# Optimization experiments

Measured on AMD Instinct MI355X. Metric: run time of the kernel, lower is better.

Reference implementation:

```python
"""Hybrid decoder layer stack (Hymba-style parallel head groups).

Each layer:
  1. mixer sub-layer: h = x + W_out[ concat(yA, yB) ] on RMSNorm(x), where one combined
     input projection feeds two parallel head groups:
       A: short gated convolution  yA = B * conv3(C * v) * silu(gA)
       B: Griffin RG-LRU branch   yB = RGLRU(conv4(xb)) * silu(gB)
  2. memory cross-attention sub-layer: h = h + XAttn(RMSNorm(h), RMSNorm(mem)), 4 heads.
A final RMSNorm is applied after the stack.

Inputs:  x (BATCH, SEQ, D_MODEL), mem (BATCH, 256, D_MODEL), per-layer parameters stacked on a
leading DEPTH axis.
Output:  (BATCH, SEQ, D_MODEL).
"""
import jax, jax.numpy as jnp
from jax import lax
import numpy as np

D_MODEL = 2048
BATCH = 1
SEQ = 8192
DEPTH = 1

N_MEM = 256
WIDTH_A = D_MODEL
WIDTH_B = D_MODEL
MIX_WIDTH = WIDTH_A + WIDTH_B
HEAD_DIM = 128
N_HEADS_B = WIDTH_B // HEAD_DIM
CONV_WIDTH_A = 3
CONV_WIDTH_B = 4
LRU_C = 8.0
XATTN_HEADS = 4
XATTN_HEAD_DIM = D_MODEL // XATTN_HEADS
IN_COLS = 4 * WIDTH_A + 2 * WIDTH_B
RMS_EPS = 1e-6


def rms_norm(x, g):
    xf = x.astype(jnp.float32)
    y = xf * lax.rsqrt(jnp.mean(xf * xf, axis=-1, keepdims=True) + RMS_EPS)
    return (y * g.astype(jnp.float32)).astype(x.dtype)


def causal_depthwise_conv(u, w, b):
    k_width = w.shape[0]
    s = u.shape[1]
    up = jnp.pad(u, ((0, 0), (k_width - 1, 0), (0, 0)))
    y = b
    for k in range(k_width):
        y = y + up[:, k:k + s] * w[k]
    return y


def _lin_rec_combine(c1, c2):
    a1, b1 = c1
    a2, b2 = c2
    return a1 * a2, a2 * b1 + b2


def rg_lru(xc, w_r, b_r, w_i, b_i, lam):
    bsz, s, _ = xc.shape
    xh = xc.reshape(bsz, s, N_HEADS_B, HEAD_DIM)
    r_pre = jnp.einsum('bshi,hij->bshj', xh, w_r).reshape(bsz, s, WIDTH_B) + b_r
    i_pre = jnp.einsum('bshi,hij->bshj', xh, w_i).reshape(bsz, s, WIDTH_B) + b_i
    r = jax.nn.sigmoid(r_pre.astype(jnp.float32))
    i = jax.nn.sigmoid(i_pre.astype(jnp.float32))
    log_a = -LRU_C * r * jax.nn.softplus(-lam.astype(jnp.float32))
    a = jnp.exp(log_a)
    mult = jnp.sqrt(-jnp.expm1(2.0 * log_a))
    mult = mult.at[:, 0].set(1.0)
    u = mult * i * xc.astype(jnp.float32)
    _, h = lax.associative_scan(_lin_rec_combine, (a, u), axis=1)
    return h.astype(xc.dtype)


def memory_cross_attention(hn, mn, w_q, w_kv, w_o):
    bsz, s, _ = hn.shape
    m = mn.shape[1]
    q = (hn @ w_q).reshape(bsz, s, XATTN_HEADS, XATTN_HEAD_DIM)
    kv = mn @ w_kv
    k = kv[..., :D_MODEL].reshape(bsz, m, XATTN_HEADS, XATTN_HEAD_DIM)
    v = kv[..., D_MODEL:].reshape(bsz, m, XATTN_HEADS, XATTN_HEAD_DIM)
    scores = jnp.einsum('bshd,bmhd->bhsm', q, k).astype(jnp.float32) * (XATTN_HEAD_DIM ** -0.5)
    p = jax.nn.softmax(scores, axis=-1).astype(v.dtype)
    o = jnp.einsum('bhsm,bmhd->bshd', p, v).reshape(bsz, s, D_MODEL)
    return o @ w_o


def setup_inputs(seed: int = 0) -> dict:
    key = jax.random.key(seed)
    ks = jax.random.split(key, 24)
    f32 = jnp.float32
    nrm = lambda k, shape, scale: jax.random.normal(k, shape, f32) * scale
    a_base = jax.random.uniform(ks[10], (DEPTH, WIDTH_B), f32, 0.9, 0.999)
    return {
        "x": nrm(ks[0], (BATCH, SEQ, D_MODEL), 1.0),
        "mem": nrm(ks[1], (BATCH, N_MEM, D_MODEL), 1.0),
        "norm_mix_g": 1.0 + nrm(ks[2], (DEPTH, D_MODEL), 0.02),
        "w_in": nrm(ks[3], (DEPTH, D_MODEL, IN_COLS), D_MODEL ** -0.5),
        "conv_a_w": nrm(ks[4], (DEPTH, CONV_WIDTH_A, WIDTH_A), CONV_WIDTH_A ** -0.5),
        "conv_a_b": nrm(ks[5], (DEPTH, WIDTH_A), 0.01),
        "conv_b_w": nrm(ks[6], (DEPTH, CONV_WIDTH_B, WIDTH_B), CONV_WIDTH_B ** -0.5),
        "conv_b_b": nrm(ks[7], (DEPTH, WIDTH_B), 0.01),
        "w_rgate": nrm(ks[8], (DEPTH, N_HEADS_B, HEAD_DIM, HEAD_DIM), HEAD_DIM ** -0.5),
        "b_rgate": nrm(ks[9], (DEPTH, WIDTH_B), 0.01),
        "w_igate": nrm(ks[11], (DEPTH, N_HEADS_B, HEAD_DIM, HEAD_DIM), HEAD_DIM ** -0.5),
        "b_igate": nrm(ks[12], (DEPTH, WIDTH_B), 0.01),
        "lru_lambda": jnp.log(a_base) - jnp.log1p(-a_base),
        "w_out": nrm(ks[13], (DEPTH, MIX_WIDTH, D_MODEL), MIX_WIDTH ** -0.5),
        "norm_x_g": 1.0 + nrm(ks[14], (DEPTH, D_MODEL), 0.02),
        "norm_mem_g": 1.0 + nrm(ks[15], (DEPTH, D_MODEL), 0.02),
        "w_q": nrm(ks[16], (DEPTH, D_MODEL, D_MODEL), D_MODEL ** -0.5),
        "w_kv": nrm(ks[17], (DEPTH, D_MODEL, 2 * D_MODEL), D_MODEL ** -0.5),
        "w_o": nrm(ks[18], (DEPTH, D_MODEL, D_MODEL), D_MODEL ** -0.5),
        "norm_f_g": 1.0 + nrm(ks[19], (D_MODEL,), 0.02),
    }


def reference(x, mem, norm_mix_g, w_in, conv_a_w, conv_a_b, conv_b_w, conv_b_b,
              w_rgate, b_rgate, w_igate, b_igate, lru_lambda, w_out,
              norm_x_g, norm_mem_g, w_q, w_kv, w_o, norm_f_g):
    h = x
    for l in range(DEPTH):
        hn = rms_norm(h, norm_mix_g[l])
        proj = hn @ w_in[l]
        v_a, b_a, c_a, g_a, x_b, g_b = jnp.split(
            proj, np.cumsum([WIDTH_A] * 4 + [WIDTH_B])[:].tolist(), axis=-1)
        y_a = b_a * causal_depthwise_conv(c_a * v_a, conv_a_w[l], conv_a_b[l])
        y_a = y_a * jax.nn.silu(g_a)
        x_c = causal_depthwise_conv(x_b, conv_b_w[l], conv_b_b[l])
        y_b = rg_lru(x_c, w_rgate[l], b_rgate[l], w_igate[l], b_igate[l], lru_lambda[l])
        y_b = y_b * jax.nn.silu(g_b)
        h = h + jnp.concatenate([y_a, y_b], axis=-1) @ w_out[l]
        h = h + memory_cross_attention(rms_norm(h, norm_x_g[l]), rms_norm(mem, norm_mem_g[l]),
                                       w_q[l], w_kv[l], w_o[l])
    return rms_norm(h, norm_f_g)
```

## Files before the change

kernel.hip:

```cpp
#include <hip/hip_runtime.h>
#include <hip/hip_cooperative_groups.h>
#include <cstdio>
#include <cstdint>
namespace cg = cooperative_groups;

#ifndef MK_N_LAUNCHES
#define MK_N_LAUNCHES 1
#endif

namespace pg8 {
#define PG8_LAS __attribute__((address_space(3)))
typedef unsigned short bf16_t;
typedef short bf16x8 __attribute__((ext_vector_type(8)));
typedef float f32x4 __attribute__((ext_vector_type(4)));
typedef unsigned u32x4 __attribute__((ext_vector_type(4)));
constexpr int BM = 256, BK = 64, HALF = 128, HTB = HALF * BK * 2, STAGE_BYTES = 8 * HTB, NXCD = 8, WGM = 8;

__host__ __device__ __forceinline__ int lds_byte(int r, int c) { const int st = (r >> 4) * 2 + (c >> 5), rr = r & 15, cc = c & 31, ob = rr * 64 + cc * 2; return st * 1024 + (ob ^ (((ob >> 9) & 1) << 5)); }
__host__ __device__ __forceinline__ void stage_rc(int b, int& R, int& C) { const int st = b / 1024, sb = b % 1024, swz = sb ^ (((sb >> 9) & 1) << 5); R = (st >> 1) * 16 + swz / 64; C = (st & 1) * 32 + (swz % 64) / 2; }
__host__ __device__ __forceinline__ int perm32(int rho) { const int n = rho >> 4, i = rho & 15; return 8 * (i >> 2) + 4 * n + (i & 3); }

struct Unit { int pm, pn; };
struct Gemm { int lda, ldb, K; };

__device__ __forceinline__ unsigned cvt_pk_bf16(float lo, float hi) { unsigned r; asm volatile("v_cvt_pk_bf16_f32 %0, %1, %2" : "=v"(r) : "v"(lo), "v"(hi)); return r; }

struct SchedStd {
    const char* A; const char* B; size_t strideA, strideB;
    int nM, nN, nwg, G, c;
    __device__ __forceinline__ void init(const void* A_, int lda, const void* B_, int ldb, int M, int N, int G_, int c_) {
        A = (const char*)A_; B = (const char*)B_; strideA = (size_t)BM * lda * 2; strideB = (size_t)BM * ldb * 2; nM = M / BM; nN = N / BM; nwg = nM * nN; G = G_; c = c_; }
    __device__ __forceinline__ bool next(int i, Unit& u) const {
        const long L = (long)i * G + c; if (L >= nwg) return false;
        int wgid = (int)L; { const int q = nwg / NXCD, r = nwg % NXCD, xcd = wgid % NXCD, off = wgid / NXCD; wgid = (xcd < r ? xcd * (q + 1) : r * (q + 1) + (xcd - r) * q) + off; }
        const int nig = WGM * nN, gid = wgid / nig, fm = gid * WGM, gsz = (nM - fm) < WGM ? (nM - fm) : WGM;
        u.pm = fm + ((wgid % nig) % gsz); u.pn = (wgid % nig) / gsz; return true;
    }
    __device__ __forceinline__ const char* a_base(const Unit& u) const { return A + (size_t)u.pm * strideA; }
    __device__ __forceinline__ const char* b_base(const Unit& u) const { return B + (size_t)u.pn * strideB; }
};

template <class Epi, class Sched, bool ALIGN_EPI>
__device__ __forceinline__ void gemm_phase(PG8_LAS unsigned char* lds, const Gemm g, const Sched& S, const Epi& E) {
    const int tid = threadIdx.x, wid = __builtin_amdgcn_readfirstlane(tid >> 6), lane = tid & 63, wr = wid >> 2, wc = wid & 3, fr = lane & 15, fq = lane >> 4;
    const int K = g.K, nt = K / BK;
    unsigned voffA[2], voffB[2];
#pragma unroll
    for (int i = 0; i < 2; ++i) { int R, C; stage_rc(tid * 16 + i * 8192, R, C); const int Rb = Epi::PERM ? ((R & ~31) + perm32(R & 31)) : R;
        voffA[i] = (unsigned)(R * g.lda + C) * 2u; voffB[i] = (unsigned)(Rb * g.ldb + C) * 2u; }
    const size_t kstep = (size_t)(BK * 2);
    const size_t hA = (size_t)HALF * g.lda * 2, hB = (size_t)HALF * g.ldb * 2;
    const unsigned ldsw = (unsigned)wid * 1024u;
    const int aoff = lds_byte(wr * 64 + fr, fq * 8), boff = lds_byte(wc * 32 + fr, fq * 8);
#define PG8_SA(b, h) (((b) * 2 + (h)) * HTB)
#define PG8_SB(b, h) ((4 + (b) * 2 + (h)) * HTB)
#define PG8_STAGE(bufoff, gbase, voff) do { _Pragma("unroll") for (int _i = 0; _i < 2; ++_i) \
        __builtin_amdgcn_global_load_lds((const unsigned*)((const char*)(gbase) + (voff)[_i]), (PG8_LAS unsigned*)(lds + (bufoff) + ldsw + _i * 8192), 16, 0, 0); } while (0)
#define PG8_LDA(dst, b, h) do { _Pragma("unroll") for (int m = 0; m < 4; ++m) _Pragma("unroll") for (int k = 0; k < 2; ++k) dst[m][k] = *(const PG8_LAS bf16x8*)(lds + PG8_SA(b, h) + aoff + m * 2048 + k * 1024); } while (0)
#define PG8_LDB(dst, b, h) do { _Pragma("unroll") for (int n = 0; n < 2; ++n) _Pragma("unroll") for (int k = 0; k < 2; ++k) dst[n][k] = *(const PG8_LAS bf16x8*)(lds + PG8_SB(b, h) + boff + n * 2048 + k * 1024); } while (0)
#define PG8_MMA(ai, bj, At, Bt) do { __builtin_amdgcn_s_setprio(1); _Pragma("unroll") for (int m = 0; m < 4; ++m) _Pragma("unroll") for (int n = 0; n < 2; ++n) _Pragma("unroll") for (int k = 0; k < 2; ++k) \
        acc[ai][bj][m][n] = __builtin_amdgcn_mfma_f32_16x16x32_bf16(Bt[n][k], At[m][k], acc[ai][bj][m][n], 0, 0, 0); __builtin_amdgcn_s_setprio(0); } while (0)
// ... 67 lines not shown
}
}

constexpr int NWAVES = 8;
constexpr int SEQ = 8192, DM = 2048, NMEM = 256, INC = 12288, MIXW = 4096, NHB = 16, HD = 128, XH = 4, XHD = 512;
constexpr float RMS_EPS = 1e-6f;
constexpr int N_PHASES = 10;

constexpr size_t MiB = 1u << 20;
constexpr size_t WS_ROWSS = 0;
constexpr size_t WS_BAR = 65536;
constexpr size_t CTL_ZERO_BYTES = 131072;
constexpr size_t WS_WG = 1 * MiB;
constexpr size_t WS_MN = 2 * MiB;
constexpr size_t WS_KB = 3 * MiB;
constexpr size_t WS_VT = 4 * MiB;
constexpr size_t WS_AGG = 5 * MiB;
constexpr size_t WS_LP = 7 * MiB;
constexpr size_t WS_WOUT = 8 * MiB;
constexpr size_t WS_WQ = 24 * MiB;
constexpr size_t WS_WO = 32 * MiB;
constexpr size_t WS_WIN = 40 * MiB;
constexpr size_t WS_WKV = 88 * MiB;
constexpr size_t WS_XN = 104 * MiB;
constexpr size_t WS_YCAT = 40 * MiB;
constexpr size_t WS_PROJ = 136 * MiB;
constexpr size_t WS_H1B = 136 * MiB;
constexpr size_t WS_Q = 168 * MiB;
constexpr size_t WS_P = 200 * MiB;
constexpr size_t WS_O = 216 * MiB;
constexpr size_t WS_END = 328 * MiB;

constexpr int RING_BYTES = 131072;
constexpr int LDS_BYTES = 147456;

#define GAS __attribute__((address_space(1)))
#define LAS __attribute__((address_space(3)))
typedef unsigned short bf16;
typedef unsigned v4u __attribute__((ext_vector_type(4)));
typedef unsigned v2u __attribute__((ext_vector_type(2)));
typedef float f32x4 __attribute__((ext_vector_type(4)));
typedef float f32x2 __attribute__((ext_vector_type(2)));
typedef short bf16x8 __attribute__((ext_vector_type(8)));
#define LDS_WAIT() asm volatile("s_waitcnt lgkmcnt(0)" ::: "memory")

__device__ __forceinline__ unsigned pk2(float lo, float hi) { return pg8::cvt_pk_bf16(lo, hi); }
__device__ __forceinline__ float bflo(unsigned v) { return __builtin_bit_cast(float, v << 16); }
__device__ __forceinline__ float bfhi(unsigned v) { return __builtin_bit_cast(float, v & 0xffff0000u); }
__device__ __forceinline__ float wave_sum(float v) {
#pragma unroll
    for (int o = 1; o < 64; o <<= 1) v += __shfl_xor(v, o);
    return v;
}
__device__ __forceinline__ float sigmoidf_(float x) { return 1.0f / (1.0f + __expf(-x)); }


#define XB_TMO      128
#define XB_XCNT(j)  (256  + 64 * (j))
#define XB_XSUB(j)  (1280 + 64 * (j))
#define XB_XGEN(j)  (2304 + 64 * (j))
#define XB_TOP      3328
#define XB_TOPGEN   3392
#define XCD_BAR_WORDS 3456
#define XB_SPIN_CAP (1u << 18)
__device__ __forceinline__ unsigned xb_ld(unsigned* p)              { return __hip_atomic_load(p, __ATOMIC_RELAXED, __HIP_MEMORY_SCOPE_AGENT); }
__device__ __forceinline__ unsigned xb_add(unsigned* p, unsigned v) { return __hip_atomic_fetch_add(p, v, __ATOMIC_RELAXED, __HIP_MEMORY_SCOPE_AGENT); }
__device__ __forceinline__ unsigned xb_xcc_id() { return (unsigned)__builtin_amdgcn_s_getreg((3 << 11) | 20) & 0xFu; }
#define XB_SPIN(cond, bar) do { unsigned _sp = 0; while (cond) { __builtin_amdgcn_s_sleep(1); \
    if ((++_sp & 255u) == 0u) { if (xb_ld(&(bar)[XB_TMO])) break; if (_sp > XB_SPIN_CAP) { atomicAdd(&(bar)[XB_TMO], 1u); break; } } } } while (0)
struct XcdBarrier { unsigned* bar; unsigned x; volatile LAS unsigned* st; };
__device__ __forceinline__ XcdBarrier xcd_barrier_post(unsigned* bar, volatile LAS unsigned* st) {
    XcdBarrier b; b.bar = bar; b.x = xb_xcc_id(); b.st = st;
    if (threadIdx.x == 0) (void)xb_add(&bar[XB_XCNT(b.x)], 1u);
    return b;
}
__device__ __forceinline__ void xcd_barrier_complete(unsigned* bar, unsigned x, unsigned& nloc, unsigned& nx) {
    const unsigned G = gridDim.x * gridDim.y * gridDim.z;
    unsigned sum, cnt, mine, sp = 0u;
    for (;;) {
        sum = 0u; cnt = 0u; mine = 0u;
#pragma unroll
        for (unsigned j = 0; j < 16; ++j) { const unsigned c = xb_ld(&bar[XB_XCNT(j)]); sum += c; cnt += (c > 0u) ? 1u : 0u; mine = (j == x) ? c : mine; }
        if (sum == G) break;
        __builtin_amdgcn_s_sleep(1);
        if ((++sp & 255u) == 0u) { if (xb_ld(&bar[XB_TMO])) break; if (sp > XB_SPIN_CAP) { atomicAdd(&bar[XB_TMO], 1u); break; } }
    }
    nloc = mine > 0u ? mine : 1u; nx = cnt > 0u ? cnt : 1u;
}
__device__ __forceinline__ void xcd_barrier(const XcdBarrier& b) {
    asm volatile("s_waitcnt vmcnt(0)" ::: "memory");
    __syncthreads();
    if (threadIdx.x == 0) {
        unsigned* bar = b.bar;
        __builtin_amdgcn_s_waitcnt(0);
        unsigned nloc = b.st[0], nx = b.st[1];
        if (nloc == 0u) { xcd_barrier_complete(bar, b.x, nloc, nx); b.st[0] = nloc; b.st[1] = nx; }
        const unsigned old = xb_add(&bar[XB_XSUB(b.x)], 1u);
        const unsigned gen = old / nloc;
        if (old + 1u == (gen + 1u) * nloc) {
            __builtin_amdgcn_fence(__ATOMIC_RELEASE, "agent");
            asm volatile("s_waitcnt vmcnt(0)" ::: "memory");
            const unsigned og = xb_add(&bar[XB_TOP], 1u);
            const unsigned tg = og / nx;
            if (og + 1u == (tg + 1u) * nx) xb_add(&bar[XB_TOPGEN], 1u);
            else XB_SPIN(xb_ld(&bar[XB_TOPGEN]) == tg, bar);
            __builtin_amdgcn_fence(__ATOMIC_ACQUIRE, "agent");
            xb_add(&bar[XB_XGEN(b.x)], 1u);
            asm volatile("s_waitcnt vmcnt(0)" ::: "memory");
        } else {
            XB_SPIN(xb_ld(&bar[XB_XGEN(b.x)]) == gen, bar);
            __builtin_amdgcn_fence(__ATOMIC_ACQUIRE, "agent");
            asm volatile("s_waitcnt vmcnt(0)" ::: "memory");
        }
    }
    __syncthreads();
}

struct Args {
    const float* in[20]; float* out; unsigned char* ws; int ph_lo, ph_hi;
};

struct Frame {
    LAS unsigned char* lds;
    int tid, lane, wave, vcu, G;
    const float *x, *mem, *g_mix, *w_in, *caw, *cab, *cbw, *cbb, *w_r, *b_r, *w_i, *b_i, *lam, *w_out, *g_x, *g_mem, *w_q, *w_kv, *w_o, *g_f;
    float* out; unsigned char* ws;
};

namespace pg8 {
__device__ __forceinline__ void store_tile_bf16(const f32x4 (&acc)[2][2][4][2], bf16_t* tile, int ldc, int wr, int wc, int fr, int fq) {
#pragma unroll
    for (int ai = 0; ai < 2; ++ai)
#pragma unroll
        for (int m = 0; m < 4; ++m) { bf16_t* rowp = tile + (size_t)(ai * HALF + wr * 64 + m * 16 + fr) * ldc + wc * 32 + 8 * fq;
#pragma unroll
            for (int bj = 0; bj < 2; ++bj) { const f32x4 v0 = acc[ai][bj][m][0], v1 = acc[ai][bj][m][1];
                u32x4 w; w.x = cvt_pk_bf16(v0[0], v0[1]); w.y = cvt_pk_bf16(v0[2], v0[3]); w.z = cvt_pk_bf16(v1[0], v1[1]); w.w = cvt_pk_bf16(v1[2], v1[3]);
                *(u32x4*)(rowp + bj * HALF) = w; } }
}
struct EpiProj {
    static constexpr bool PERM = true, AFTER_DRAIN = false;
    bf16_t* O; int ldc;
    __device__ __forceinline__ void operator()(const f32x4 (&acc)[2][2][4][2], const Unit& u, int wr, int wc, int fr, int fq) const {
        store_tile_bf16(acc, O + (size_t)u.pm * BM * ldc + (size_t)u.pn * BM, ldc, wr, wc, fr, fq); }
};
struct SchedKV {
    const char* mn; const char* wkv; int G, c;
    __device__ __forceinline__ bool next(int i, Unit& u) const { const int L = i * G + c; if (L >= 16) return false; u.pm = L; u.pn = 0; return true; }
    __device__ __forceinline__ const char* a_base(const Unit& u) const { return u.pm < 8 ? mn : wkv + (size_t)(2048 + (u.pm - 8) * 256) * 2048 * 2; }
    __device__ __forceinline__ const char* b_base(const Unit& u) const { return u.pm < 8 ? wkv + (size_t)(u.pm * 256) * 2048 * 2 : mn; }
};
struct EpiKV {
    static constexpr bool PERM = true, AFTER_DRAIN = false;
    bf16_t* Kb; bf16_t* Vt;
    __device__ __forceinline__ void operator()(const f32x4 (&acc)[2][2][4][2], const Unit& u, int wr, int wc, int fr, int fq) const {
        if (u.pm < 8) store_tile_bf16(acc, Kb + (size_t)u.pm * BM, 2048, wr, wc, fr, fq);
        else store_tile_bf16(acc, Vt + (size_t)(u.pm - 8) * BM * 256, 256, wr, wc, fr, fq); }
};
struct EpiRes1 {
    static constexpr bool PERM = true, AFTER_DRAIN = false;
    const float* x; float* h1; bf16_t* h1b; float* rowss;
    __device__ __forceinline__ void operator()(const f32x4 (&acc)[2][2][4][2], const Unit& u, int wr, int wc, int fr, int fq) const {
#pragma unroll
        for (int ai = 0; ai < 2; ++ai)
#pragma unroll
            for (int m = 0; m < 4; ++m) { const int row = u.pm * BM + ai * HALF + wr * 64 + m * 16 + fr; float ss = 0.f;
#pragma unroll
                for (int bj = 0; bj < 2; ++bj) { const size_t off = (size_t)row * DM + u.pn * BM + bj * HALF + wc * 32 + 8 * fq;
                    const f32x4 v0 = *(const f32x4*)(x + off) + acc[ai][bj][m][0], v1 = *(const f32x4*)(x + off + 4) + acc[ai][bj][m][1];
                    *(f32x4*)(h1 + off) = v0; *(f32x4*)(h1 + off + 4) = v1;
                    ss += (v0[0] * v0[0] + v0[1] * v0[1]) + (v0[2] * v0[2] + v0[3] * v0[3]) + (v1[0] * v1[0] + v1[1] * v1[1]) + (v1[2] * v1[2] + v1[3] * v1[3]);
                    u32x4 w; w.x = cvt_pk_bf16(v0[0], v0[1]); w.y = cvt_pk_bf16(v0[2], v0[3]); w.z = cvt_pk_bf16(v1[0], v1[1]); w.w = cvt_pk_bf16(v1[2], v1[3]);
// ... 118 lines not shown
    for (int j = 0; j < 8; ++j) { const f32x4 gg = gr[64 * j]; v2u o; o.x = pk2(v[j][0] * rstd * gg[0], v[j][1] * rstd * gg[1]); o.y = pk2(v[j][2] * rstd * gg[2], v[j][3] * rstd * gg[3]); o8[64 * j] = o; }
}
__device__ __forceinline__ void p0_prologue(Frame& F) {
    LAS float* scr = (LAS float*)(F.lds + F.wave * 16384);
    const int gw = F.vcu * NWAVES + F.wave, NGW = F.G * NWAVES;
    bf16* Win_t = (bf16*)(F.ws + WS_WIN); bf16* Wout_t = (bf16*)(F.ws + WS_WOUT); bf16* Wq_t = (bf16*)(F.ws + WS_WQ); bf16* Wkv_t = (bf16*)(F.ws + WS_WKV); bf16* Wo_t = (bf16*)(F.ws + WS_WO); bf16* Wg_t = (bf16*)(F.ws + WS_WG);
    constexpr int I_IN = (DM / 64) * (INC / 32), I_OUT = (MIXW / 64) * (DM / 32), I_Q = (DM / 64) * (DM / 32), I_KV = (DM / 64) * (2 * DM / 32), I_O = I_Q, I_G = 2 * NHB * 8;
    constexpr int NITEMS = I_IN + I_OUT + I_Q + I_KV + I_O + I_G;
    for (int m = gw; m < SEQ; m += NGW) rms_row_to_bf16(F.x + (size_t)m * DM, F.g_mix, (bf16*)(F.ws + WS_XN) + (size_t)m * DM, F.lane);
    for (int m = gw; m < NMEM; m += NGW) rms_row_to_bf16(F.mem + (size_t)m * DM, F.g_mem, (bf16*)(F.ws + WS_MN) + (size_t)m * DM, F.lane);
    for (int it = gw; it < NITEMS; it += NGW) {
        int r = it;
        if (r < I_IN) { p0_transpose_item(F.w_in, DM, INC, Win_t, 0, nullptr, scr, r, F.lane); continue; } r -= I_IN;
        if (r < I_OUT) { p0_transpose_item(F.w_out, MIXW, DM, Wout_t, 0, nullptr, scr, r, F.lane); continue; } r -= I_OUT;
        if (r < I_Q) { p0_transpose_item(F.w_q, DM, DM, Wq_t, 0, F.g_x, scr, r, F.lane); continue; } r -= I_Q;
        if (r < I_KV) { p0_transpose_item(F.w_kv, DM, 2 * DM, Wkv_t, 0, nullptr, scr, r, F.lane); continue; } r -= I_KV;
        if (r < I_O) { p0_transpose_item(F.w_o, DM, DM, Wo_t, 0, nullptr, scr, r, F.lane); continue; } r -= I_O;
        { const int gate = r / (NHB * 8), hh = (r / 8) % NHB, sub = r % 8;
          p0_transpose_item((gate ? F.w_i : F.w_r) + (size_t)hh * HD * HD, HD, HD, Wg_t + (size_t)hh * 256 * HD, gate * HD, nullptr, scr, sub, F.lane); }
    }
    float* rowss = (float*)(F.ws + WS_ROWSS);
    for (int i = F.vcu * NWAVES * 64 + F.tid; i < SEQ; i += F.G * NWAVES * 64) rowss[i] = 0.f;
}

__device__ __forceinline__ void conva_unit(Frame& F, int cidx) {
    const bf16* proj = (const bf16*)(F.ws + WS_PROJ); bf16* ycat = (bf16*)(F.ws + WS_YCAT);
    const int chb = (F.tid & 255) * 8, tstart = cidx * 32 + (F.tid >> 8) * 16;
    f32x4 w0[2], w1[2], w2[2], bb[2], cm2[2], cm1[2];
#pragma unroll
    for (int e = 0; e < 2; ++e) { w0[e] = *(const f32x4*)(F.caw + chb + 4 * e); w1[e] = *(const f32x4*)(F.caw + DM + chb + 4 * e); w2[e] = *(const f32x4*)(F.caw + 2 * DM + chb + 4 * e); bb[e] = *(const f32x4*)(F.cab + chb + 4 * e);
        cm2[e] = (f32x4){0.f, 0.f, 0.f, 0.f}; cm1[e] = cm2[e]; }
#pragma unroll
    for (int k = 0; k < 2; ++k) { const int tt = tstart - 2 + k;
        if (tt >= 0) { const v4u v = *(const v4u*)(proj + (size_t)tt * INC + chb), c = *(const v4u*)(proj + (size_t)tt * INC + 2 * DM + chb);
            f32x4 c0 = (f32x4){bflo(c.x) * bflo(v.x), bfhi(c.x) * bfhi(v.x), bflo(c.y) * bflo(v.y), bfhi(c.y) * bfhi(v.y)};
            f32x4 c1 = (f32x4){bflo(c.z) * bflo(v.z), bfhi(c.z) * bfhi(v.z), bflo(c.w) * bflo(v.w), bfhi(c.w) * bfhi(v.w)};
            if (k == 0) { cm2[0] = c0; cm2[1] = c1; } else { cm1[0] = c0; cm1[1] = c1; } } }
#pragma unroll 4
    for (int r = 0; r < 16; ++r) { const size_t ro = (size_t)(tstart + r) * INC + chb;
        const v4u v = *(const v4u*)(proj + ro), b = *(const v4u*)(proj + ro + DM), c = *(const v4u*)(proj + ro + 2 * DM), g = *(const v4u*)(proj + ro + 3 * DM);
        const f32x4 c0 = (f32x4){bflo(c.x) * bflo(v.x), bfhi(c.x) * bfhi(v.x), bflo(c.y) * bflo(v.y), bfhi(c.y) * bfhi(v.y)};
        const f32x4 c1 = (f32x4){bflo(c.z) * bflo(v.z), bfhi(c.z) * bfhi(v.z), bflo(c.w) * bflo(v.w), bfhi(c.w) * bfhi(v.w)};
        const f32x4 cv0 = bb[0] + w0[0] * cm2[0] + w1[0] * cm1[0] + w2[0] * c0, cv1 = bb[1] + w0[1] * cm2[1] + w1[1] * cm1[1] + w2[1] * c1;
        const f32x4 g0 = (f32x4){bflo(g.x), bfhi(g.x), bflo(g.y), bfhi(g.y)}, g1 = (f32x4){bflo(g.z), bfhi(g.z), bflo(g.w), bfhi(g.w)};
        const f32x4 b0 = (f32x4){bflo(b.x), bfhi(b.x), bflo(b.y), bfhi(b.y)}, b1 = (f32x4){bflo(b.z), bfhi(b.z), bflo(b.w), bfhi(b.w)};
        f32x4 y0, y1;
#pragma unroll
        for (int e = 0; e < 4; ++e) { y0[e] = b0[e] * cv0[e] * g0[e] * sigmoidf_(g0[e]); y1[e] = b1[e] * cv1[e] * g1[e] * sigmoidf_(g1[e]); }
        v4u o; o.x = pk2(y0[0], y0[1]); o.y = pk2(y0[2], y0[3]); o.z = pk2(y1[0], y1[1]); o.w = pk2(y1[2], y1[3]);
        *(v4u*)(ycat + (size_t)(tstart + r) * MIXW + chb) = o;
        cm2[0] = cm1[0]; cm2[1] = cm1[1]; cm1[0] = c0; cm1[1] = c1; }
}

constexpr int SC_XB = 0, SC_XBS = 272, SC_XF = 64 * 272, SC_XFS = 528, SC_GT = SC_XF + 64 * 528, SC_GTS = 272;
template <int PASS>
__device__ __forceinline__ void scan_unit(Frame& F, int c, int h) {
    LAS unsigned char* L = F.lds;
    const bf16* proj = (const bf16*)(F.ws + WS_PROJ);
    const int tid = F.tid, lane = F.lane, w = F.wave, fr = lane & 15, fq = lane >> 4, t0 = c * 64;
    const int chl = w * 16 + fr, ch = h * HD + chl;
    float hin = 0.f;
    if (PASS == 1) { const f32x2* ag = (const f32x2*)(F.ws + WS_AGG) + ch;
#pragma unroll 8
        for (int cc = 0; cc < c; ++cc) { const f32x2 v = ag[(size_t)cc * DM]; hin = v[0] * hin + v[1]; } }
    {
        const int cg8 = tid & 15, chb = h * HD + cg8 * 8;
        f32x4 wk[4][2], bb[2];
#pragma unroll
        for (int k = 0; k < 4; ++k) { wk[k][0] = *(const f32x4*)(F.cbw + k * DM + chb); wk[k][1] = *(const f32x4*)(F.cbw + k * DM + chb + 4); }
        bb[0] = *(const f32x4*)(F.cbb + chb); bb[1] = *(const f32x4*)(F.cbb + chb + 4);
#pragma unroll
        for (int it = 0; it < 2; ++it) { const int r = (tid >> 4) + it * 32, t = t0 + r;
            f32x4 a0 = bb[0], a1 = bb[1];
#pragma unroll
            for (int k = 0; k < 4; ++k) { const int tt = t - 3 + k;
                if (tt >= 0) { const v4u v = *(const v4u*)(proj + (size_t)tt * INC + 4 * DM + chb);
                    a0 += wk[k][0] * (f32x4){bflo(v.x), bfhi(v.x), bflo(v.y), bfhi(v.y)}; a1 += wk[k][1] * (f32x4){bflo(v.z), bfhi(v.z), bflo(v.w), bfhi(v.w)}; } }
            v4u o; o.x = pk2(a0[0], a0[1]); o.y = pk2(a0[2], a0[3]); o.z = pk2(a1[0], a1[1]); o.w = pk2(a1[2], a1[3]);
            *(LAS v4u*)(L + SC_XB + r * SC_XBS + cg8 * 16) = o;
            *(LAS f32x4*)(L + SC_XF + r * SC_XFS + cg8 * 32) = a0; *(LAS f32x4*)(L + SC_XF + r * SC_XFS + cg8 * 32 + 16) = a1;
            if (PASS == 1) { const v4u gv = *(const v4u*)(proj + (size_t)t * INC + 5 * DM + chb); *(LAS v4u*)(L + SC_GT + r * SC_GTS + cg8 * 16) = gv; } }
    }
    const bf16* wg = (const bf16*)(F.ws + WS_WG) + ((size_t)(h * 256 + chl)) * HD + fq * 8;
    bf16x8 br[4], bi[4];
#pragma unroll
    for (int ks = 0; ks < 4; ++ks) { br[ks] = *(const bf16x8*)(wg + ks * 32); bi[ks] = *(const bf16x8*)(wg + HD * HD + ks * 32); }
    const float brg = F.b_r[ch], big = F.b_i[ch], c8 = -8.0f * log1pf(expf(-F.lam[ch]));
    __syncthreads();
    f32x4 ar[4], ai[4];
#pragma unroll
    for (int rb = 0; rb < 4; ++rb) { ar[rb] = (f32x4){0.f, 0.f, 0.f, 0.f}; ai[rb] = ar[rb];
#pragma unroll
        for (int ks = 0; ks < 4; ++ks) { const bf16x8 a = *(const LAS bf16x8*)(L + SC_XB + (rb * 16 + fr) * SC_XBS + (ks * 32 + fq * 8) * 2);
            ar[rb] = __builtin_amdgcn_mfma_f32_16x16x32_bf16(a, br[ks], ar[rb], 0, 0, 0); ai[rb] = __builtin_amdgcn_mfma_f32_16x16x32_bf16(a, bi[ks], ai[rb], 0, 0, 0); } }
    f32x4 Pv[4], Hv[4];
#pragma unroll
    for (int rb = 0; rb < 4; ++rb) { float Pc = 1.f, Hc = 0.f;
#pragma unroll
        for (int idx = 0; idx < 4; ++idx) { const int tl = rb * 16 + fq * 4 + idx;
            const float xc = *(const LAS float*)(L + SC_XF + tl * SC_XFS + chl * 4);
            const float r = sigmoidf_(ar[rb][idx] + brg), ig = sigmoidf_(ai[rb][idx] + big);
            const float la = c8 * r, a = expf(la); float mult = sqrtf(-expm1f(2.0f * la)); if (t0 + tl == 0) mult = 1.0f;
            const float uu = mult * ig * xc;
            Hc = a * Hc + uu; Pc *= a; Pv[rb][idx] = Pc; Hv[rb][idx] = Hc; } }
    float hcar = hin, Pchunk = 1.f;
#pragma unroll
    for (int rb = 0; rb < 4; ++rb) {
        float Pt = Pv[rb][3], Ht = Hv[rb][3];
        float Pp = __shfl_up(Pt, 16), Hp = __shfl_up(Ht, 16); if (fq >= 1) { Ht = Pt * Hp + Ht; Pt = Pt * Pp; }
        Pp = __shfl_up(Pt, 32); Hp = __shfl_up(Ht, 32); if (fq >= 2) { Ht = Pt * Hp + Ht; Pt = Pt * Pp; }
        float Pe = __shfl_up(Pt, 16), He = __shfl_up(Ht, 16); if (fq == 0) { Pe = 1.f; He = 0.f; }
        const float Ptot = __shfl(Pt, fr + 48), Htot = __shfl(Ht, fr + 48);
        if (PASS == 1) { const float hent = Pe * hcar + He;
#pragma unroll
            for (int idx = 0; idx < 4; ++idx) { const int tl = rb * 16 + fq * 4 + idx; const float hv = Pv[rb][idx] * hent + Hv[rb][idx];
                LAS unsigned short* gp = (LAS unsigned short*)(L + SC_GT + tl * SC_GTS + chl * 2);
                const float g = __builtin_bit_cast(float, (unsigned)(*gp) << 16); const float y = hv * g * sigmoidf_(g);
                *gp = (unsigned short)(pk2(y, 0.f) & 0xffffu); } }
        hcar = Ptot * hcar + Htot; Pchunk *= Ptot;
    }
    if (PASS == 0) { if (fq == 0) *((f32x2*)(F.ws + WS_AGG) + (size_t)c * DM + ch) = (f32x2){Pchunk, hcar}; __syncthreads(); }
    else { __syncthreads();
        bf16* ycat = (bf16*)(F.ws + WS_YCAT);
#pragma unroll
        for (int it = 0; it < 2; ++it) { const int r = (tid >> 4) + it * 32, cg8 = tid & 15;
            *(v4u*)(ycat + (size_t)(t0 + r) * MIXW + DM + h * HD + cg8 * 8) = *(const LAS v4u*)(L + SC_GT + r * SC_GTS + cg8 * 16); }
        __syncthreads(); }
}

__device__ __forceinline__ void final_norm_row(float* row, const float* g, int lane) {
    f32x4* xr = (f32x4*)row + lane; const f32x4* gr = (const f32x4*)g + lane;
    f32x4 v[8]; float s = 0.f;
#pragma unroll
    for (int j = 0; j < 8; ++j) { v[j] = xr[64 * j]; s += (v[j][0] * v[j][0] + v[j][1] * v[j][1]) + (v[j][2] * v[j][2] + v[j][3] * v[j][3]); }
    const float rstd = 1.0f / sqrtf(wave_sum(s) * (1.0f / DM) + RMS_EPS);
#pragma unroll
    for (int j = 0; j < 8; ++j) xr[64 * j] = v[j] * rstd * gr[64 * j];
}

__global__ void __launch_bounds__(NWAVES * 64, 2) hymba_fwd(Args args) {
    extern __shared__ __attribute__((aligned(16))) unsigned char lds[];
    cg::grid_group grid = cg::this_grid();
    Frame F;
    F.lds = (LAS unsigned char*)lds;
    F.tid = threadIdx.x; F.lane = F.tid & 63; F.wave = __builtin_amdgcn_readfirstlane(F.tid >> 6);
    F.G = gridDim.x; { const int bx = blockIdx.x; F.vcu = (F.G % 8 == 0) ? (bx % 8) * (F.G / 8) + bx / 8 : bx; }
    F.x = args.in[0]; F.mem = args.in[1]; F.g_mix = args.in[2]; F.w_in = args.in[3]; F.caw = args.in[4]; F.cab = args.in[5]; F.cbw = args.in[6]; F.cbb = args.in[7];
    F.w_r = args.in[8]; F.b_r = args.in[9]; F.w_i = args.in[10]; F.b_i = args.in[11]; F.lam = args.in[12]; F.w_out = args.in[13]; F.g_x = args.in[14]; F.g_mem = args.in[15];
    F.w_q = args.in[16]; F.w_kv = args.in[17]; F.w_o = args.in[18]; F.g_f = args.in[19]; F.out = args.out; F.ws = args.ws;
    unsigned char* ws = args.ws;
    const int lo = args.ph_lo, hi = args.ph_hi;
    volatile LAS unsigned* MISC = (volatile LAS unsigned*)(F.lds + RING_BYTES + 64);
    if (F.tid < 2) MISC[F.tid] = 0u;
    __syncthreads();
    XcdBarrier bar = xcd_barrier_post((unsigned*)(ws + WS_BAR), MISC);
    if (lo < 0) grid.sync();
#define IN(k) (lo <= (k) && (k) < hi)
#define SEAM(k) do { if (IN(k) && IN((k) + 1)) xcd_barrier(bar); } while (0)

    if (IN(0)) { p0_prologue(F); }
    SEAM(0);
    if (IN(1)) {
        { pg8::Gemm g{DM, DM, DM}; pg8::SchedStd S; S.init(ws + WS_XN, DM, ws + WS_WIN, DM, SEQ, INC, F.G, (int)blockIdx.x);
          pg8::EpiProj E{(pg8::bf16_t*)(ws + WS_PROJ), INC};
          pg8::gemm_phase<pg8::EpiProj, pg8::SchedStd, true>(F.lds, g, S, E); }
        { pg8::Gemm g{DM, DM, DM}; pg8::SchedKV S{(const char*)(ws + WS_MN), (const char*)(ws + WS_WKV), F.G, (int)blockIdx.x};
          pg8::EpiKV E{(pg8::bf16_t*)(ws + WS_KB), (pg8::bf16_t*)(ws + WS_VT)};
          pg8::gemm_phase<pg8::EpiKV, pg8::SchedKV, true>(F.lds, g, S, E); }
    }
    SEAM(1);
    if (IN(2)) {
        for (int u = F.vcu; u < SEQ / 32; u += F.G) conva_unit(F, u);
        for (int u = F.vcu; u < 128 * NHB; u += F.G) scan_unit<0>(F, u >> 4, u & 15);
    }
    SEAM(2);
    if (IN(3)) {
        for (int u = F.vcu; u < 128 * NHB; u += F.G) scan_unit<1>(F, u >> 4, u & 15);
    }
    SEAM(3);
    if (IN(4)) {
        pg8::Gemm g{MIXW, MIXW, MIXW}; pg8::SchedStd S; S.init(ws + WS_YCAT, MIXW, ws + WS_WOUT, MIXW, SEQ, DM, F.G, (int)blockIdx.x);
        pg8::EpiRes1 E{F.x, F.out, (pg8::bf16_t*)(ws + WS_H1B), (float*)(ws + WS_ROWSS)};
        pg8::gemm_phase<pg8::EpiRes1, pg8::SchedStd, true>(F.lds, g, S, E);
    }
    SEAM(4);
    if (IN(5)) {
        pg8::Gemm g{DM, DM, DM}; pg8::SchedStd S; S.init(ws + WS_H1B, DM, ws + WS_WQ, DM, SEQ, DM, F.G, (int)blockIdx.x);
        pg8::EpiQ E{(pg8::bf16_t*)(ws + WS_Q), (const float*)(ws + WS_ROWSS), 0.04419417382415922f * 1.4426950408889634f};
        pg8::gemm_phase<pg8::EpiQ, pg8::SchedStd, true>(F.lds, g, S, E);
    }
    SEAM(5);
    if (IN(6)) {
        pg8::Gemm g{DM, DM, XHD}; pg8::SchedS S{(const char*)(ws + WS_Q), (const char*)(ws + WS_KB), F.G, (int)blockIdx.x};
        pg8::EpiSoftmax E{(pg8::bf16_t*)(ws + WS_P), (float*)(ws + WS_LP)};
        pg8::gemm_phase<pg8::EpiSoftmax, pg8::SchedS, false>(F.lds, g, S, E);
    }
    SEAM(6);
    if (IN(7)) {
        pg8::Gemm g{1024, 256, 256}; pg8::SchedO S{(const char*)(ws + WS_P), (const char*)(ws + WS_VT), F.G, (int)blockIdx.x};
        pg8::EpiO E{(pg8::bf16_t*)(ws + WS_O), (const float*)(ws + WS_LP)};
        pg8::gemm_phase<pg8::EpiO, pg8::SchedO, true>(F.lds, g, S, E);
    }
    SEAM(7);
    if (IN(8)) {
        pg8::Gemm g{DM, DM, DM}; pg8::SchedStd S; S.init(ws + WS_O, DM, ws + WS_WO, DM, SEQ, DM, F.G, (int)blockIdx.x);
        pg8::EpiRes2 E{F.out};
        pg8::gemm_phase<pg8::EpiRes2, pg8::SchedStd, true>(F.lds, g, S, E);
    }
    SEAM(8);
    if (IN(9)) {
        const int gw = F.vcu * NWAVES + F.wave, NGW = F.G * NWAVES;
        for (int m = gw; m < SEQ; m += NGW) final_norm_row(F.out + (size_t)m * DM, F.g_f, F.lane);
    }
#undef IN
#undef SEAM
}

extern "C" void kernel_launch(void* const* d_in, const int* in_sizes, int n_in, void* d_out, int out_size, void* d_ws, size_t ws_size, hipStream_t stream) {
    static int grid = 0;
    if (grid == 0) {
        if (n_in != 20 || out_size != SEQ * DM || ws_size < WS_END) { fprintf(stderr, "kernel_launch: unexpected shapes (n_in %d out %d ws %zu)\n", n_in, out_size, ws_size); grid = -1; return; }
        int dev = 0, cus = 0, per_cu = 0;
        if (hipGetDevice(&dev) != hipSuccess || hipDeviceGetAttribute(&cus, hipDeviceAttributeMultiprocessorCount, dev) != hipSuccess) { grid = -1; return; }
        if (hipFuncSetAttribute((const void*)hymba_fwd, hipFuncAttributeMaxDynamicSharedMemorySize, LDS_BYTES) != hipSuccess) { fprintf(stderr, "kernel_launch: hipFuncSetAttribute failed\n"); grid = -1; return; }
        if (hipOccupancyMaxActiveBlocksPerMultiprocessor(&per_cu, (const void*)hymba_fwd, NWAVES * 64, LDS_BYTES) != hipSuccess || per_cu < 1) { fprintf(stderr, "kernel_launch: occupancy query says %d\n", per_cu); }
        (void)hipGetLastError();
        grid = cus;
    }
    if (grid < 0) return;
    if (hipMemsetAsync((char*)d_ws, 0, CTL_ZERO_BYTES, stream) != hipSuccess) { fprintf(stderr, "kernel_launch: memset failed\n"); return; }
    Args a{};
    for (int i = 0; i < 20; ++i) a.in[i] = (const float*)d_in[i];
    a.out = (float*)d_out; a.ws = (unsigned char*)d_ws;
#if MK_N_LAUNCHES == 1
    a.ph_lo = 0; a.ph_hi = N_PHASES;
    void* kargs[] = {&a};
    hipError_t e = hipLaunchCooperativeKernel((const void*)hymba_fwd, dim3(grid), dim3(NWAVES * 64), kargs, LDS_BYTES, stream);
    if (e != hipSuccess) fprintf(stderr, "kernel_launch: cooperative launch failed: %s\n", hipGetErrorString(e));
#else
    for (int p = 0; p < N_PHASES; ++p) {
        a.ph_lo = p; a.ph_hi = p + 1;
        void* kargs[] = {&a};
        hipError_t e = hipLaunchCooperativeKernel((const void*)hymba_fwd, dim3(grid), dim3(NWAVES * 64), kargs, LDS_BYTES, stream);
        if (e != hipSuccess) { fprintf(stderr, "kernel_launch: launch %d failed: %s\n", p, hipGetErrorString(e)); break; }
    }
#endif
}
```

Before: 1.144 ms.

## Restructure RG-LRU scan into 512-step super-chunks with LDS-staged conv inputs

The RG-LRU chunked scan now processes 512-timestep groups per work unit instead of 64-step chunks. Each unit loads the gate weights and conv weights once, stages the raw conv inputs (with a 3-row halo) through LDS, and prefetches the next 64-row tile into registers while computing the current one. This shrinks the cross-chunk carry aggregation from up to 128 serial steps to 16 and cuts redundant global reads from the 4-tap conv. It also swaps the sigmoid/exp/sqrt math for hardware exp2/rcp/sqrt intrinsics and generalises the launch loop into a phase plan with per-launch barrier slots, at the cost of fewer parallel units (16×16) and more LDS use per unit.

After: 963.8 us. 15.7% less time.

```diff
diff --git a/kernel.hip b/kernel.hip
--- a/kernel.hip
+++ b/kernel.hip
@@ -4,9 +4,7 @@
 #include <cstdint>
 namespace cg = cooperative_groups;
 
-#ifndef MK_N_LAUNCHES
-#define MK_N_LAUNCHES 1
-#endif
+#define PHASE_PLAN {{0, 10}}
 
 namespace pg8 {
 #define PG8_LAS __attribute__((address_space(3)))
@@ -180,7 +178,7 @@
     for (int o = 1; o < 64; o <<= 1) v += __shfl_xor(v, o);
     return v;
 }
-__device__ __forceinline__ float sigmoidf_(float x) { return 1.0f / (1.0f + __expf(-x)); }
+__device__ __forceinline__ float sigmoidf_(float x) { return __builtin_amdgcn_rcpf(1.0f + __builtin_amdgcn_exp2f(-1.4426950408889634f * x)); }
 
 
 #define XB_TMO      128
@@ -245,7 +243,7 @@
 }
 
 struct Args {
-    const float* in[20]; float* out; unsigned char* ws; int ph_lo, ph_hi;
+    const float* in[20]; float* out; unsigned char* ws; int ph_lo, ph_hi, li, pad;
 };
 
 struct Frame {
@@ -470,80 +468,92 @@
         cm2[0] = cm1[0]; cm2[1] = cm1[1]; cm1[0] = c0; cm1[1] = c1; }
 }
 
-constexpr int SC_XB = 0, SC_XBS = 272, SC_XF = 64 * 272, SC_XFS = 528, SC_GT = SC_XF + 64 * 528, SC_GTS = 272;
+constexpr int SC_RAW = 0, SC_RAWS = 272, SC_XB = 18432, SC_XBS = 272, SC_XF = 35840, SC_XFS = 528, SC_GT = 69632, SC_GTS = 272, SC_GTB = 17408;
+constexpr int NGRP = SEQ / 512;
+__device__ __forceinline__ float fast_sigmoid(float x) { return __builtin_amdgcn_rcpf(1.0f + __builtin_amdgcn_exp2f(-1.4426950408889634f * x)); }
 template <int PASS>
-__device__ __forceinline__ void scan_unit(Frame& F, int c, int h) {
+__device__ __forceinline__ void scan_super(Frame& F, int g, int h) {
     LAS unsigned char* L = F.lds;
     const bf16* proj = (const bf16*)(F.ws + WS_PROJ);
-    const int tid = F.tid, lane = F.lane, w = F.wave, fr = lane & 15, fq = lane >> 4, t0 = c * 64;
+    const int tid = F.tid, lane = F.lane, w = F.wave, fr = lane & 15, fq = lane >> 4;
     const int chl = w * 16 + fr, ch = h * HD + chl;
-    float hin = 0.f;
+    const int cg8 = tid & 15, r0 = tid >> 4, chb = h * HD + cg8 * 8;
+    f32x4 wk[4][2], bb[2];
+#pragma unroll
+    for (int k = 0; k < 4; ++k) { wk[k][0] = *(const f32x4*)(F.cbw + k * DM + chb); wk[k][1] = *(const f32x4*)(F.cbw + k * DM + chb + 4); }
+    bb[0] = *(const f32x4*)(F.cbb + chb); bb[1] = *(const f32x4*)(F.cbb + chb + 4);
+    const bf16* wg = (const bf16*)(F.ws + WS_WG) + ((size_t)(h * 256 + chl)) * HD + fq * 8;
+    bf16x8 br[4], bi[4];
+#pragma unroll
+    for (int ks = 0; ks < 4; ++ks) { br[ks] = *(const bf16x8*)(wg + ks * 32); bi[ks] = *(const bf16x8*)(wg + HD * HD + ks * 32); }
+    const float brg = F.b_r[ch], big = F.b_i[ch], c8l = -8.0f * 1.4426950408889634f * log1pf(expf(-F.lam[ch]));
+    float hcar = 0.f, Pacc = 1.f;
     if (PASS == 1) { const f32x2* ag = (const f32x2*)(F.ws + WS_AGG) + ch;
-#pragma unroll 8
-        for (int cc = 0; cc < c; ++cc) { const f32x2 v = ag[(size_t)cc * DM]; hin = v[0] * hin + v[1]; } }
-    {
-        const int cg8 = tid & 15, chb = h * HD + cg8 * 8;
-        f32x4 wk[4][2], bb[2];
-#pragma unroll
-        for (int k = 0; k < 4; ++k) { wk[k][0] = *(const f32x4*)(F.cbw + k * DM + chb); wk[k][1] = *(const f32x4*)(F.cbw + k * DM + chb + 4); }
-        bb[0] = *(const f32x4*)(F.cbb + chb); bb[1] = *(const f32x4*)(F.cbb + chb + 4);
-#pragma unroll
-        for (int it = 0; it < 2; ++it) { const int r = (tid >> 4) + it * 32, t = t0 + r;
+        for (int gg = 0; gg < g; ++gg) { const f32x2 v = ag[(size_t)gg * DM]; hcar = v[0] * hcar + v[1]; } }
+    v4u pr[3], pg[2];
+#define SC_LOADTILE(T0) do { _Pragma("unroll") for (int i_ = 0; i_ < 3; ++i_) { const int p_ = tid + i_ * 512, tt_ = (T0) - 3 + (p_ >> 4); pr[i_] = (v4u){0u, 0u, 0u, 0u}; \
+        if (p_ < 1072 && tt_ >= 0) pr[i_] = *(const v4u*)(proj + (size_t)tt_ * INC + 4 * DM + h * HD + (p_ & 15) * 8); } \
+        if (PASS == 1) { _Pragma("unroll") for (int i_ = 0; i_ < 2; ++i_) { const int p_ = tid + i_ * 512; pg[i_] = *(const v4u*)(proj + (size_t)((T0) + (p_ >> 4)) * INC + 5 * DM + h * HD + (p_ & 15) * 8); } } } while (0)
+    SC_LOADTILE(g * 512);
+    for (int cc = 0; cc < 8; ++cc) {
+        const int t0 = g * 512 + cc * 64; const int gtb = SC_GT + (cc & 1) * SC_GTB;
+#pragma unroll
+        for (int i = 0; i < 3; ++i) { const int p = tid + i * 512; if (p < 1072) *(LAS v4u*)(L + SC_RAW + (p >> 4) * SC_RAWS + (p & 15) * 16) = pr[i]; }
+        if (PASS == 1) {
+#pragma unroll
+            for (int i = 0; i < 2; ++i) { const int p = tid + i * 512; *(LAS v4u*)(L + gtb + (p >> 4) * SC_GTS + (p & 15) * 16) = pg[i]; } }
+        __syncthreads();
+        if (cc < 7) SC_LOADTILE(t0 + 64);
+#pragma unroll
+        for (int it = 0; it < 2; ++it) { const int r = r0 + it * 32;
             f32x4 a0 = bb[0], a1 = bb[1];
 #pragma unroll
-            for (int k = 0; k < 4; ++k) { const int tt = t - 3 + k;
-                if (tt >= 0) { const v4u v = *(const v4u*)(proj + (size_t)tt * INC + 4 * DM + chb);
-                    a0 += wk[k][0] * (f32x4){bflo(v.x), bfhi(v.x), bflo(v.y), bfhi(v.y)}; a1 += wk[k][1] * (f32x4){bflo(v.z), bfhi(v.z), bflo(v.w), bfhi(v.w)}; } }
+            for (int k = 0; k < 4; ++k) { const v4u v = *(const LAS v4u*)(L + SC_RAW + (r + k) * SC_RAWS + cg8 * 16);
+                a0 += wk[k][0] * (f32x4){bflo(v.x), bfhi(v.x), bflo(v.y), bfhi(v.y)}; a1 += wk[k][1] * (f32x4){bflo(v.z), bfhi(v.z), bflo(v.w), bfhi(v.w)}; }
             v4u o; o.x = pk2(a0[0], a0[1]); o.y = pk2(a0[2], a0[3]); o.z = pk2(a1[0], a1[1]); o.w = pk2(a1[2], a1[3]);
             *(LAS v4u*)(L + SC_XB + r * SC_XBS + cg8 * 16) = o;
-            *(LAS f32x4*)(L + SC_XF + r * SC_XFS + cg8 * 32) = a0; *(LAS f32x4*)(L + SC_XF + r * SC_XFS + cg8 * 32 + 16) = a1;
-            if (PASS == 1) { const v4u gv = *(const v4u*)(proj + (size_t)t * INC + 5 * DM + chb); *(LAS v4u*)(L + SC_GT + r * SC_GTS + cg8 * 16) = gv; } }
-    }
-    const bf16* wg = (const bf16*)(F.ws + WS_WG) + ((size_t)(h * 256 + chl)) * HD + fq * 8;
-    bf16x8 br[4], bi[4];
-#pragma unroll
-    for (int ks = 0; ks < 4; ++ks) { br[ks] = *(const bf16x8*)(wg + ks * 32); bi[ks] = *(const bf16x8*)(wg + HD * HD + ks * 32); }
-    const float brg = F.b_r[ch], big = F.b_i[ch], c8 = -8.0f * log1pf(expf(-F.lam[ch]));
+            *(LAS f32x4*)(L + SC_XF + r * SC_XFS + cg8 * 32) = a0; *(LAS f32x4*)(L + SC_XF + r * SC_XFS + cg8 * 32 + 16) = a1; }
+        __syncthreads();
+        f32x4 ar[4], ai[4];
+#pragma unroll
+        for (int rb = 0; rb < 4; ++rb) { ar[rb] = (f32x4){0.f, 0.f, 0.f, 0.f}; ai[rb] = ar[rb];
+#pragma unroll
+            for (int ks = 0; ks < 4; ++ks) { const bf16x8 a = *(const LAS bf16x8*)(L + SC_XB + (rb * 16 + fr) * SC_XBS + (ks * 32 + fq * 8) * 2);
+                ar[rb] = __builtin_amdgcn_mfma_f32_16x16x32_bf16(a, br[ks], ar[rb], 0, 0, 0); ai[rb] = __builtin_amdgcn_mfma_f32_16x16x32_bf16(a, bi[ks], ai[rb], 0, 0, 0); } }
+        f32x4 Pv[4], Hv[4];
+#pragma unroll
+        for (int rb = 0; rb < 4; ++rb) { float Pc = 1.f, Hc = 0.f;
+#pragma unroll
+            for (int idx = 0; idx < 4; ++idx) { const int tl = rb * 16 + fq * 4 + idx;
+                const float xc = *(const LAS float*)(L + SC_XF + tl * SC_XFS + chl * 4);
+                const float r = fast_sigmoid(ar[rb][idx] + brg), ig = fast_sigmoid(ai[rb][idx] + big);
+                const float a = __builtin_amdgcn_exp2f(c8l * r); float mult = __builtin_amdgcn_sqrtf(fmaxf(1.0f - a * a, 0.f)); if (t0 + tl == 0) mult = 1.0f;
+                const float uu = mult * ig * xc;
+                Hc = a * Hc + uu; Pc *= a; Pv[rb][idx] = Pc; Hv[rb][idx] = Hc; } }
+#pragma unroll
+        for (int rb = 0; rb < 4; ++rb) {
+            float Pt = Pv[rb][3], Ht = Hv[rb][3];
+            float Pp = __shfl_up(Pt, 16), Hp = __shfl_up(Ht, 16); if (fq >= 1) { Ht = Pt * Hp + Ht; Pt = Pt * Pp; }
+            Pp = __shfl_up(Pt, 32); Hp = __shfl_up(Ht, 32); if (fq >= 2) { Ht = Pt * Hp + Ht; Pt = Pt * Pp; }
+            float Pe = __shfl_up(Pt, 16), He = __shfl_up(Ht, 16); if (fq == 0) { Pe = 1.f; He = 0.f; }
+            const float Ptot = __shfl(Pt, fr + 48), Htot = __shfl(Ht, fr + 48);
+            if (PASS == 1) { const float hent = Pe * hcar + He;
+#pragma unroll
+                for (int idx = 0; idx < 4; ++idx) { const int tl = rb * 16 + fq * 4 + idx; const float hv = Pv[rb][idx] * hent + Hv[rb][idx];
+                    LAS unsigned short* gp = (LAS unsigned short*)(L + gtb + tl * SC_GTS + chl * 2);
+                    const float gg = __builtin_bit_cast(float, (unsigned)(*gp) << 16); const float y = hv * gg * fast_sigmoid(gg);
+                    *gp = (unsigned short)(pk2(y, 0.f) & 0xffffu); } }
+            hcar = Ptot * hcar + Htot; Pacc *= Ptot;
+        }
+        if (PASS == 1) { __syncthreads();
+            bf16* ycat = (bf16*)(F.ws + WS_YCAT);
+#pragma unroll
+            for (int it = 0; it < 2; ++it) { const int r = r0 + it * 32;
+                *(v4u*)(ycat + (size_t)(t0 + r) * MIXW + DM + h * HD + cg8 * 8) = *(const LAS v4u*)(L + gtb + r * SC_GTS + cg8 * 16); } }
+    }
+#undef SC_LOADTILE
+    if (PASS == 0) { if (fq == 0) *((f32x2*)(F.ws + WS_AGG) + (size_t)g * DM + ch) = (f32x2){Pacc, hcar}; }
     __syncthreads();
-    f32x4 ar[4], ai[4];
-#pragma unroll
-    for (int rb = 0; rb < 4; ++rb) { ar[rb] = (f32x4){0.f, 0.f, 0.f, 0.f}; ai[rb] = ar[rb];
-#pragma unroll
-        for (int ks = 0; ks < 4; ++ks) { const bf16x8 a = *(const LAS bf16x8*)(L + SC_XB + (rb * 16 + fr) * SC_XBS + (ks * 32 + fq * 8) * 2);
-            ar[rb] = __builtin_amdgcn_mfma_f32_16x16x32_bf16(a, br[ks], ar[rb], 0, 0, 0); ai[rb] = __builtin_amdgcn_mfma_f32_16x16x32_bf16(a, bi[ks], ai[rb], 0, 0, 0); } }
-    f32x4 Pv[4], Hv[4];
-#pragma unroll
-    for (int rb = 0; rb < 4; ++rb) { float Pc = 1.f, Hc = 0.f;
-#pragma unroll
-        for (int idx = 0; idx < 4; ++idx) { const int tl = rb * 16 + fq * 4 + idx;
-            const float xc = *(const LAS float*)(L + SC_XF + tl * SC_XFS + chl * 4);
-            const float r = sigmoidf_(ar[rb][idx] + brg), ig = sigmoidf_(ai[rb][idx] + big);
-            const float la = c8 * r, a = expf(la); float mult = sqrtf(-expm1f(2.0f * la)); if (t0 + tl == 0) mult = 1.0f;
-            const float uu = mult * ig * xc;
-            Hc = a * Hc + uu; Pc *= a; Pv[rb][idx] = Pc; Hv[rb][idx] = Hc; } }
-    float hcar = hin, Pchunk = 1.f;
-#pragma unroll
-    for (int rb = 0; rb < 4; ++rb) {
-        float Pt = Pv[rb][3], Ht = Hv[rb][3];
-        float Pp = __shfl_up(Pt, 16), Hp = __shfl_up(Ht, 16); if (fq >= 1) { Ht = Pt * Hp + Ht; Pt = Pt * Pp; }
-        Pp = __shfl_up(Pt, 32); Hp = __shfl_up(Ht, 32); if (fq >= 2) { Ht = Pt * Hp + Ht; Pt = Pt * Pp; }
-        float Pe = __shfl_up(Pt, 16), He = __shfl_up(Ht, 16); if (fq == 0) { Pe = 1.f; He = 0.f; }
-        const float Ptot = __shfl(Pt, fr + 48), Htot = __shfl(Ht, fr + 48);
-        if (PASS == 1) { const float hent = Pe * hcar + He;
-#pragma unroll
-            for (int idx = 0; idx < 4; ++idx) { const int tl = rb * 16 + fq * 4 + idx; const float hv = Pv[rb][idx] * hent + Hv[rb][idx];
-                LAS unsigned short* gp = (LAS unsigned short*)(L + SC_GT + tl * SC_GTS + chl * 2);
-                const float g = __builtin_bit_cast(float, (unsigned)(*gp) << 16); const float y = hv * g * sigmoidf_(g);
-                *gp = (unsigned short)(pk2(y, 0.f) & 0xffffu); } }
-        hcar = Ptot * hcar + Htot; Pchunk *= Ptot;
-    }
-    if (PASS == 0) { if (fq == 0) *((f32x2*)(F.ws + WS_AGG) + (size_t)c * DM + ch) = (f32x2){Pchunk, hcar}; __syncthreads(); }
-    else { __syncthreads();
-        bf16* ycat = (bf16*)(F.ws + WS_YCAT);
-#pragma unroll
-        for (int it = 0; it < 2; ++it) { const int r = (tid >> 4) + it * 32, cg8 = tid & 15;
-            *(v4u*)(ycat + (size_t)(t0 + r) * MIXW + DM + h * HD + cg8 * 8) = *(const LAS v4u*)(L + SC_GT + r * SC_GTS + cg8 * 16); }
-        __syncthreads(); }
 }
 
 __device__ __forceinline__ void final_norm_row(float* row, const float* g, int lane) {
@@ -571,7 +581,7 @@
     volatile LAS unsigned* MISC = (volatile LAS unsigned*)(F.lds + RING_BYTES + 64);
     if (F.tid < 2) MISC[F.tid] = 0u;
     __syncthreads();
-    XcdBarrier bar = xcd_barrier_post((unsigned*)(ws + WS_BAR), MISC);
+    XcdBarrier bar = xcd_barrier_post((unsigned*)(ws + WS_BAR) + args.li * XCD_BAR_WORDS, MISC);
     if (lo < 0) grid.sync();
 #define IN(k) (lo <= (k) && (k) < hi)
 #define SEAM(k) do { if (IN(k) && IN((k) + 1)) xcd_barrier(bar); } while (0)
@@ -589,11 +599,11 @@
     SEAM(1);
     if (IN(2)) {
         for (int u = F.vcu; u < SEQ / 32; u += F.G) conva_unit(F, u);
-        for (int u = F.vcu; u < 128 * NHB; u += F.G) scan_unit<0>(F, u >> 4, u & 15);
+        for (int u = F.vcu; u < NGRP * NHB; u += F.G) scan_super<0>(F, u >> 4, u & 15);
     }
     SEAM(2);
     if (IN(3)) {
-        for (int u = F.vcu; u < 128 * NHB; u += F.G) scan_unit<1>(F, u >> 4, u & 15);
+        for (int u = F.vcu; u < NGRP * NHB; u += F.G) scan_super<1>(F, u >> 4, u & 15);
     }
     SEAM(3);
     if (IN(4)) {
@@ -650,17 +660,11 @@
     Args a{};
     for (int i = 0; i < 20; ++i) a.in[i] = (const float*)d_in[i];
     a.out = (float*)d_out; a.ws = (unsigned char*)d_ws;
-#if MK_N_LAUNCHES == 1
-    a.ph_lo = 0; a.ph_hi = N_PHASES;
-    void* kargs[] = {&a};
-    hipError_t e = hipLaunchCooperativeKernel((const void*)hymba_fwd, dim3(grid), dim3(NWAVES * 64), kargs, LDS_BYTES, stream);
-    if (e != hipSuccess) fprintf(stderr, "kernel_launch: cooperative launch failed: %s\n", hipGetErrorString(e));
-#else
-    for (int p = 0; p < N_PHASES; ++p) {
-        a.ph_lo = p; a.ph_hi = p + 1;
+    static const int plan[][2] = PHASE_PLAN;
+    for (int li = 0; li < (int)(sizeof(plan) / sizeof(plan[0])); ++li) {
+        a.ph_lo = plan[li][0]; a.ph_hi = plan[li][1]; a.li = li;
         void* kargs[] = {&a};
         hipError_t e = hipLaunchCooperativeKernel((const void*)hymba_fwd, dim3(grid), dim3(NWAVES * 64), kargs, LDS_BYTES, stream);
-        if (e != hipSuccess) { fprintf(stderr, "kernel_launch: launch %d failed: %s\n", p, hipGetErrorString(e)); break; }
-    }
-#endif
-}
+        if (e != hipSuccess) { fprintf(stderr, "kernel_launch: cooperative launch %d failed: %s\n", li, hipGetErrorString(e)); break; }
+    }
+}
```
